# Performance work log

Measured on AMD Instinct MI355X. Metric: run time of the kernel, lower is better.

## Reference

```python
import math
import jax
import jax.numpy as jnp
from jax import lax
import numpy as np

D_MODEL = 1024
BATCH = 16
SEQ = 2048
DEPTH = 2

GRID_W = 64
CTX_LEN = 256
Q_BLOCK = 128
ROPE_THETA = 10000.0
EPS = 1e-6
N_MOD = 9

HEAD_DIM = 64
GROUP_WIDTH = D_MODEL // 4
N_HEADS_A = GROUP_WIDTH // HEAD_DIM
N_KV_A = N_HEADS_A // 2
GQA_GROUP = N_HEADS_A // N_KV_A
N_HEADS_C = GROUP_WIDTH // HEAD_DIM
DIFF_DIM = HEAD_DIM // 2
DIFF_VDIM = HEAD_DIM
GMLP_GROUPS = GROUP_WIDTH // HEAD_DIM
GMLP_GROUP_DIM = HEAD_DIM
GMLP_WIDTH = GROUP_WIDTH
CHUNK = 128
CONV_CH = GROUP_WIDTH
CONV_K = 31
D_FF = ((8 * D_MODEL // 3 + 127) // 128) * 128

IN_SPLITS = (
    N_HEADS_A * HEAD_DIM,
    N_HEADS_C * 2 * DIFF_DIM,
    N_KV_A * HEAD_DIM,
    N_KV_A * HEAD_DIM,
    N_HEADS_C * 2 * DIFF_DIM,
    N_HEADS_C * DIFF_VDIM,
    2 * GMLP_WIDTH,
    2 * CONV_CH,
)
IN_COLS = sum(IN_SPLITS)
KV_LO = IN_SPLITS[0] + IN_SPLITS[1]
KV_HI = KV_LO + sum(IN_SPLITS[2:6])


def rms_norm(x, g):
    x32 = x.astype(jnp.float32)
    y = x32 * lax.rsqrt(jnp.mean(x32 * x32, axis=-1, keepdims=True) + EPS)
    return y.astype(x.dtype) * g


def split_cols(x, sizes):
    return jnp.split(x, np.cumsum(sizes)[:-1].tolist(), axis=-1)


def adaln(cvec, w, b):
    m = jax.nn.silu(cvec) @ w + b
    return m.reshape(m.shape[:-1] + (N_MOD, 1, D_MODEL))


def modulate(h, g, mod, i):
    return rms_norm(h, g) * (1 + mod[..., i + 1, :, :]) + mod[..., i, :, :]


def swiglu(x, w_in, w_out):
    a, b = jnp.split(x @ w_in, 2, axis=-1)
    return (jax.nn.silu(a) * b) @ w_out


def axial_rope_tables(row, col, head_dim):
    quarter = head_dim // 4
    inv = ROPE_THETA ** (-jnp.arange(quarter, dtype=jnp.float32) / quarter)
    ang = jnp.concatenate([row.astype(jnp.float32)[:, None] * inv,
                           col.astype(jnp.float32)[:, None] * inv], axis=-1)
    return jnp.cos(ang), jnp.sin(ang)


def apply_rope(x, cos, sin):
    x1, x2 = jnp.split(x, 2, axis=-1)
    cos = cos.astype(x.dtype)
    sin = sin.astype(x.dtype)
    return jnp.concatenate([x1 * cos - x2 * sin, x1 * sin + x2 * cos], axis=-1)


def sweep_query_blocks(fn, q):
    n, d = q.shape[-2], q.shape[-1]
    qb = jnp.moveaxis(q.reshape(q.shape[:-2] + (n // Q_BLOCK, Q_BLOCK, d)), -3, 0)
    out = jnp.moveaxis(lax.map(fn, qb), 0, -3)
    return out.reshape(out.shape[:-3] + (n, out.shape[-1]))


def to_heads(x, n_heads, d):
    b, n, _ = x.shape
    return x.reshape(b, n, n_heads, d).transpose(0, 2, 1, 3)


def gqa_q_heads(q, g):
    b, n, _ = q.shape
    q = rms_norm(q.reshape(b, n, N_KV_A, GQA_GROUP, HEAD_DIM), g)
    return q.transpose(0, 2, 3, 1, 4)


def gqa_attend(q, k, v):
    s = jnp.einsum('bkgqd,bksd->bkgqs', q, k) * HEAD_DIM ** -0.5
    p = jax.nn.softmax(s.astype(jnp.float32), axis=-1).astype(v.dtype)
    return jnp.einsum('bkgqs,bksd->bkgqd', p, v)


def merge_gqa(o):
    b, kv, g, n, d = o.shape
    return o.transpose(0, 3, 1, 2, 4).reshape(b, n, kv * g * d)


def diff_qk_heads(x):
    b, n, _ = x.shape
    return x.reshape(b, n, N_HEADS_C, 2, DIFF_DIM).transpose(0, 2, 3, 1, 4)


def diff_lambda(lp, lam_init):
    lp = lp.astype(jnp.float32)
    return jnp.exp(jnp.sum(lp[0] * lp[1])) - jnp.exp(jnp.sum(lp[2] * lp[3])) + lam_init


def diff_attend(q, k, v, lam):
    s = jnp.einsum('bhcqd,bhcsd->bhcqs', q, k) * DIFF_DIM ** -0.5
    p = jax.nn.softmax(s.astype(jnp.float32), axis=-1)
    a = (p[:, :, 0] - lam * p[:, :, 1]).astype(v.dtype)
    return jnp.einsum('bhqs,bhsd->bhqd', a, v)


def diff_finish(o, g_sub, lam_init):
    o = rms_norm(o, g_sub) * (1.0 - lam_init)
    b, h, n, d = o.shape
    return o.transpose(0, 2, 1, 3).reshape(b, n, h * d)


def chunk_gmlp(uv, g_v, w_s, b_s):
    u, v = jnp.split(jax.nn.gelu(uv), 2, axis=-1)
    v = rms_norm(v, g_v)
    b, n, _ = v.shape
    vb = v.reshape(b, n // CHUNK, CHUNK, GMLP_GROUPS, GMLP_GROUP_DIM)
    mixed = jnp.einsum('gpq,bcqgd->bcpgd', w_s, vb) + jnp.transpose(b_s)[:, :, None]
    return u * mixed.reshape(b, n, GMLP_WIDTH)


def conformer_conv(glu_in, w_dw, b_dw, g_n):
    a, gate = jnp.split(glu_in, 2, axis=-1)
    y = a * jax.nn.sigmoid(gate)
    y = lax.conv_general_dilated(
        y, w_dw[:, None, :], window_strides=(1,), padding=[(CONV_K // 2, CONV_K // 2)],
        dimension_numbers=('NWC', 'WIO', 'NWC'), feature_group_count=CONV_CH) + b_dw
    return jax.nn.silu(rms_norm(y, g_n))


def setup_inputs(seed: int = 0) -> dict:
    key = jax.random.key(seed)
    ks = jax.random.split(key, 24)
    f32 = jnp.float32

    def nrm(k, shape, scale):
        return jax.random.normal(k, shape, f32) * scale

    return {
        "x": nrm(ks[0], (BATCH, SEQ, D_MODEL), 1.0),
        "c": nrm(ks[1], (BATCH, D_MODEL), 1.0),
        "ctx": nrm(ks[2], (BATCH, CTX_LEN, D_MODEL), 1.0),
        "c_ctx": nrm(ks[3], (D_MODEL,), 1.0),
        "w_ada": nrm(ks[4], (DEPTH, D_MODEL, N_MOD * D_MODEL), 0.5 * D_MODEL ** -0.5),
        "b_ada": nrm(ks[5], (DEPTH, N_MOD * D_MODEL), 0.02),
        "g_norm": 1.0 + nrm(ks[6], (DEPTH, 3, D_MODEL), 0.02),
        "w_ff1_in": nrm(ks[7], (DEPTH, D_MODEL, 2 * D_FF), D_MODEL ** -0.5),
        "w_ff1_out": nrm(ks[8], (DEPTH, D_FF, D_MODEL), D_FF ** -0.5),
        "w_ff2_in": nrm(ks[9], (DEPTH, D_MODEL, 2 * D_FF), D_MODEL ** -0.5),
        "w_ff2_out": nrm(ks[10], (DEPTH, D_FF, D_MODEL), D_FF ** -0.5),
        "w_in": nrm(ks[11], (DEPTH, D_MODEL, IN_COLS), D_MODEL ** -0.5),
        "w_out": nrm(ks[12], (DEPTH, D_MODEL, D_MODEL), D_MODEL ** -0.5),
        "g_q_a": 1.0 + nrm(ks[13], (DEPTH, HEAD_DIM), 0.02),
        "g_k_a": 1.0 + nrm(ks[14], (DEPTH, HEAD_DIM), 0.02),
        "lam_c": nrm(ks[15], (DEPTH, 4, DIFF_DIM), 0.1),
        "g_sub_c": 1.0 + nrm(ks[16], (DEPTH, DIFF_VDIM), 0.02),
        "g_v_b": 1.0 + nrm(ks[17], (DEPTH, GMLP_WIDTH), 0.02),
        "w_s_b": nrm(ks[18], (DEPTH, GMLP_GROUPS, CHUNK, CHUNK), CHUNK ** -0.5),
        "b_s_b": 1.0 + nrm(ks[19], (DEPTH, GMLP_GROUPS, CHUNK), 0.02),
        "w_dw_d": nrm(ks[20], (DEPTH, CONV_K, CONV_CH), CONV_K ** -0.5),
        "b_dw_d": nrm(ks[21], (DEPTH, CONV_CH), 0.02),
        "g_conv_d": 1.0 + nrm(ks[22], (DEPTH, CONV_CH), 0.02),
        "g_final": 1.0 + nrm(ks[23], (D_MODEL,), 0.02),
    }


def reference(x, c, ctx, c_ctx, w_ada, b_ada, g_norm, w_ff1_in, w_ff1_out, w_ff2_in,
              w_ff2_out, w_in, w_out, g_q_a, g_k_a, lam_c, g_sub_c, g_v_b, w_s_b, b_s_b,
              w_dw_d, b_dw_d, g_conv_d, g_final):
    n = x.shape[1]
    rows = n // GRID_W
    row = jnp.repeat(jnp.arange(rows, dtype=jnp.int32), GRID_W)
    col = jnp.tile(jnp.arange(GRID_W, dtype=jnp.int32), rows)
    cos_a, sin_a = axial_rope_tables(row, col, HEAD_DIM)
    cos_c, sin_c = axial_rope_tables(row, col, DIFF_DIM)

    h, hc = x, ctx
    for l in range(DEPTH):
        last = l == DEPTH - 1
        m = adaln(c, w_ada[l], b_ada[l])
        mc = adaln(c_ctx, w_ada[l], b_ada[l])

        h = h + 0.5 * m[..., 2, :, :] * swiglu(modulate(h, g_norm[l, 0], m, 0), w_ff1_in[l], w_ff1_out[l])
        hc = hc + 0.5 * mc[..., 2, :, :] * swiglu(modulate(hc, g_norm[l, 0], mc, 0), w_ff1_in[l], w_ff1_out[l])

        hn = modulate(h, g_norm[l, 1], m, 3)
        hcn = modulate(hc, g_norm[l, 1], mc, 3)
        qa, qc, ka, va, kc, vc, uv, glu = split_cols(hn @ w_in[l], IN_SPLITS)
        if last:
            ka_x, va_x, kc_x, vc_x = split_cols(hcn @ w_in[l, :, KV_LO:KV_HI], IN_SPLITS[2:6])
        else:
            qa_x, qc_x, ka_x, va_x, kc_x, vc_x, uv_x, glu_x = split_cols(hcn @ w_in[l], IN_SPLITS)
        ka_x = rms_norm(to_heads(ka_x, N_KV_A, HEAD_DIM), g_k_a[l])
        va_x = to_heads(va_x, N_KV_A, HEAD_DIM)
        kc_x = diff_qk_heads(kc_x)
        vc_x = to_heads(vc_x, N_HEADS_C, DIFF_VDIM)
        lam_init = 0.8 - 0.6 * math.exp(-0.3 * l)
        lam = diff_lambda(lam_c[l], lam_init)

        qa_h = apply_rope(gqa_q_heads(qa, g_q_a[l]), cos_a, sin_a)
        ka_all = jnp.concatenate(
            [apply_rope(rms_norm(to_heads(ka, N_KV_A, HEAD_DIM), g_k_a[l]), cos_a, sin_a), ka_x], axis=2)
        va_all = jnp.concatenate([to_heads(va, N_KV_A, HEAD_DIM), va_x], axis=2)
        oa = merge_gqa(sweep_query_blocks(lambda qb: gqa_attend(qb, ka_all, va_all), qa_h))

        qc_h = apply_rope(diff_qk_heads(qc), cos_c, sin_c)
        kc_all = jnp.concatenate([apply_rope(diff_qk_heads(kc), cos_c, sin_c), kc_x], axis=3)
        vc_all = jnp.concatenate([to_heads(vc, N_HEADS_C, DIFF_VDIM), vc_x], axis=2)
        oc = diff_finish(sweep_query_blocks(lambda qb: diff_attend(qb, kc_all, vc_all, lam), qc_h),
                         g_sub_c[l], lam_init)

        ob = chunk_gmlp(uv, g_v_b[l], w_s_b[l], b_s_b[l])
        od = conformer_conv(glu, w_dw_d[l], b_dw_d[l], g_conv_d[l])

        mix = jnp.concatenate([oa, oc, ob, od], axis=-1) @ w_out[l]
        h = h + m[..., 5, :, :] * mix

        if not last:
            oa_x = merge_gqa(gqa_attend(gqa_q_heads(qa_x, g_q_a[l]), ka_x, va_x))
            oc_x = diff_finish(diff_attend(diff_qk_heads(qc_x), kc_x, vc_x, lam), g_sub_c[l], lam_init)
            ob_x = chunk_gmlp(uv_x, g_v_b[l], w_s_b[l], b_s_b[l])
            od_x = conformer_conv(glu_x, w_dw_d[l], b_dw_d[l], g_conv_d[l])
            mix_x = jnp.concatenate([oa_x, oc_x, ob_x, od_x], axis=-1) @ w_out[l]
            hc = hc + mc[..., 5, :, :] * mix_x

        h = h + 0.5 * m[..., 8, :, :] * swiglu(modulate(h, g_norm[l, 2], m, 6), w_ff2_in[l], w_ff2_out[l])
        if not last:
            hc = hc + 0.5 * mc[..., 8, :, :] * swiglu(modulate(hc, g_norm[l, 2], mc, 6), w_ff2_in[l], w_ff2_out[l])

    return rms_norm(h, g_final)
```

## Files before the change

### kernel.hip

```cpp
#include <hip/hip_runtime.h>
#include <hip/hip_cooperative_groups.h>
#include <cstdint>
#include <cstdio>
#include <cmath>
namespace cg = cooperative_groups;

#ifndef N_LAUNCH_MODE
#define N_LAUNCH_MODE 1
#endif

typedef unsigned short bf16_t;
typedef short bf16x8 __attribute__((ext_vector_type(8)));
typedef short s16x4 __attribute__((ext_vector_type(4)));
typedef float f32x4 __attribute__((ext_vector_type(4)));
typedef float f32x2 __attribute__((ext_vector_type(2)));
typedef float f32x16 __attribute__((ext_vector_type(16)));
typedef unsigned u32x2 __attribute__((ext_vector_type(2)));
typedef unsigned u32x4 __attribute__((ext_vector_type(4)));
typedef __bf16 bf2_t __attribute__((ext_vector_type(2)));
#define DI __device__ __forceinline__

constexpr int D = 1024, NB = 16, SEQ = 2048, CTX = 256, NLAT = NB * SEQ, NCTX = NB * CTX, NTOK = NLAT + NCTX;
constexpr int DFF = 2816, INC = 2304, KEYS = SEQ + CTX, DEPTH = 2, MODW = 9 * D;
constexpr int NTHR = 512;
constexpr int LDS_BYTES = 135168;
constexpr float EPS = 1e-6f;

DI unsigned pk2(float a, float b) { f32x2 v = {a, b}; bf2_t r = __builtin_convertvector(v, bf2_t); return __builtin_bit_cast(unsigned, r); }
DI float bf2f(bf16_t v) { return __uint_as_float(((unsigned)v) << 16); }
DI float bflo(unsigned v) { return __uint_as_float(v << 16); }
DI float bfhi(unsigned v) { return __uint_as_float(v & 0xffff0000u); }
DI bf16_t f2bf(float a) { return (bf16_t)(pk2(a, 0.f) & 0xffffu); }
DI float silu_f(float x) { return x / (1.f + __expf(-x)); }
DI float sigmoid_f(float x) { return 1.f / (1.f + __expf(-x)); }
DI float gelu_f(float x) { float u = 1.5957691216057308f * (x + 0.044715f * x * x * x); return x / (1.f + __expf(-u)); }
DI int TID() { int t = __builtin_amdgcn_workitem_id_x(); asm volatile("" : "+v"(t)); return t; }
DI float wave_sum(float v) {
#pragma unroll
    for (int o = 32; o >= 1; o >>= 1) v += __shfl_xor(v, o);
    return v;
}

struct Params {
    const float *x, *c, *ctx, *c_ctx, *w_ada, *b_ada, *g_norm, *w_ff1_in, *w_ff1_out, *w_ff2_in, *w_ff2_out, *w_in, *w_out, *g_q_a, *g_k_a, *lam_c,
        *g_sub_c, *g_v_b, *w_s_b, *b_s_b, *w_dw_d, *b_dw_d, *g_conv_d, *g_final;
    float* out;
    bf16_t *Wff1in, *Wff1out, *Wff2in, *Wff2out, *Win, *Wout, *Ws;
    float *mods, *ropeA, *ropeC, *hc;
    bf16_t *xn, *hid, *QA, *KA, *VtA, *QC, *KC, *VtC, *U, *VN, *Y, *cat;
};

DI void sincos_d(double x, double& s, double& c) {
    double k = rint(x * 0.15915494309189535);
    double r = fma(-k, 6.283185307179586, x);
    r = fma(-k, 2.4492935982947064e-16, r);
    double r2 = r * r, as = 1.0, ac = 1.0;
#pragma unroll
    for (int n = 14; n >= 1; --n) {
        as = 1.0 - r2 / (double)((2 * n) * (2 * n + 1)) * as;
        ac = 1.0 - r2 / (double)((2 * n - 1) * (2 * n)) * ac;
    }
    s = r * as; c = ac;
}

constexpr int T_FFIN = (D / 64) * (2 * DFF / 64), T_FFOUT = (DFF / 64) * (D / 64), T_WIN = (D / 64) * (INC / 64), T_WOUT = (D / 64) * (D / 64);
constexpr int T_LAYER = 2 * T_FFIN + 2 * T_FFOUT + T_WIN + T_WOUT;
constexpr int U_TR = DEPTH * T_LAYER, U_WS = 32, U_ADA = 288, U_ROPE = 192;
constexpr int U_P0 = U_TR + U_WS + U_ADA + U_ROPE;

DI void transpose_unit(const float* src, bf16_t* dst, int K, int N, int perm, int ti, float* tile) {
    const int tn = N / 64, kt = ti / tn, nt = ti % tn, k0 = kt * 64, n0 = nt * 64;
    int sc0 = n0;
    if (perm == 1) { int t = n0 >> 8, j = n0 & 255; sc0 = j < 128 ? t * 128 + j : DFF + t * 128 + (j - 128); }
    else if (perm == 2 && n0 >= 1792) { int m = n0 - 1792, t = m >> 8, j = m & 255; sc0 = j < 128 ? 1792 + t * 128 + j : 2048 + t * 128 + (j - 128); }
    const int t = TID();
    {
        const int kk = t >> 4, c4 = (t & 15) * 4;
#pragma unroll
        for (int i = 0; i < 2; ++i) {
            const int k = kk + 32 * i;
            f32x4 v = *(const f32x4*)(src + (size_t)(k0 + k) * N + sc0 + c4);
            tile[k * 65 + c4 + 0] = v[0]; tile[k * 65 + c4 + 1] = v[1]; tile[k * 65 + c4 + 2] = v[2]; tile[k * 65 + c4 + 3] = v[3];
        }
    }
    __syncthreads();
    {
        const int n = t >> 3, k8 = (t & 7) * 8;
        u32x4 o;
        o[0] = pk2(tile[(k8 + 0) * 65 + n], tile[(k8 + 1) * 65 + n]);
        o[1] = pk2(tile[(k8 + 2) * 65 + n], tile[(k8 + 3) * 65 + n]);
        o[2] = pk2(tile[(k8 + 4) * 65 + n], tile[(k8 + 5) * 65 + n]);
        o[3] = pk2(tile[(k8 + 6) * 65 + n], tile[(k8 + 7) * 65 + n]);
        *(u32x4*)(dst + (size_t)(n0 + n) * K + k0 + k8) = o;
    }
    __syncthreads();
}

DI void phase_prologue(const Params& p, char* smem) {
    const int t = TID();
    for (int u = blockIdx.x; u < U_P0; u += gridDim.x) {
        if (u < U_TR) {
            const int l = u / T_LAYER; int r = u % T_LAYER;
            const float* src; bf16_t* dst; int K, N, perm;
            if (r < T_FFIN) { src = p.w_ff1_in + (size_t)l * D * 2 * DFF; dst = p.Wff1in + (size_t)l * D * 2 * DFF; K = D; N = 2 * DFF; perm = 1; }
            else if ((r -= T_FFIN) < T_FFOUT) { src = p.w_ff1_out + (size_t)l * D * DFF; dst = p.Wff1out + (size_t)l * D * DFF; K = DFF; N = D; perm = 0; }
            else if ((r -= T_FFOUT) < T_FFIN) { src = p.w_ff2_in + (size_t)l * D * 2 * DFF; dst = p.Wff2in + (size_t)l * D * 2 * DFF; K = D; N = 2 * DFF; perm = 1; }
            else if ((r -= T_FFIN) < T_FFOUT) { src = p.w_ff2_out + (size_t)l * D * DFF; dst = p.Wff2out + (size_t)l * D * DFF; K = DFF; N = D; perm = 0; }
            else if ((r -= T_FFOUT) < T_WIN) { src = p.w_in + (size_t)l * D * INC; dst = p.Win + (size_t)l * D * INC; K = D; N = INC; perm = 2; }
            else { r -= T_WIN; src = p.w_out + (size_t)l * D * D; dst = p.Wout + (size_t)l * D * D; K = D; N = D; perm = 0; }
            transpose_unit(src, dst, K, N, perm, r, (float*)smem);
        } else if (u < U_TR + U_WS) {
            const int e0 = (u - U_TR) * 4096 + t * 8;
            f32x4 a = *(const f32x4*)(p.w_s_b + e0), b = *(const f32x4*)(p.w_s_b + e0 + 4);
            u32x4 o; o[0] = pk2(a[0], a[1]); o[1] = pk2(a[2], a[3]); o[2] = pk2(b[0], b[1]); o[3] = pk2(b[2], b[3]);
            *(u32x4*)(p.Ws + e0) = o;
        } else if (u < U_TR + U_WS + U_ADA) {
            const int uu = u - U_TR - U_WS, l = uu / 144, col0 = (uu % 144) * 64;
            float* s = (float*)smem;
            float* red = s + 17 * 1024;
            for (int i = t; i < 17 * 1024; i += NTHR) { const int r = i >> 10, k = i & 1023; const float v = r < 16 ? p.c[r * D + k] : p.c_ctx[k]; s[i] = silu_f(v); }
            __syncthreads();
            const int col = t & 63, ks = t >> 6;
            float acc[17];
#pragma unroll
            for (int r = 0; r < 17; ++r) acc[r] = 0.f;
            const float* w = p.w_ada + (size_t)l * D * MODW + (size_t)(ks * 128) * MODW + col0 + col;
            for (int k = 0; k < 128; ++k) {
                const float wv = w[(size_t)k * MODW];
#pragma unroll
                for (int r = 0; r < 17; ++r) acc[r] += s[r * 1024 + ks * 128 + k] * wv;
            }
#pragma unroll
            for (int r = 0; r < 17; ++r) red[(ks * 17 + r) * 64 + col] = acc[r];
            __syncthreads();
            for (int i = t; i < 17 * 64; i += NTHR) {
                const int r = i >> 6, cc = i & 63; float sum = 0.f;
#pragma unroll
                for (int q = 0; q < 8; ++q) sum += red[(q * 17 + r) * 64 + cc];
                p.mods[((size_t)l * 17 + r) * MODW + col0 + cc] = sum + p.b_ada[(size_t)l * MODW + col0 + cc];
            }
            __syncthreads();
        } else {
            const int e = (u - U_TR - U_WS - U_ADA) * 512 + t;
            const int pos = e / 48, j = e % 48, row = pos >> 6, col = pos & 63;
            float ang; float* dst;
            if (j < 32) { const float inv = exp2f(-(float)(j & 15) * (13.287712379549449f / 16.f)); ang = (float)(j < 16 ? row : col) * inv; dst = p.ropeA + ((size_t)pos * 32 + j) * 2; }
            else { const int jj = j - 32; const float inv = exp2f(-(float)(jj & 7) * (13.287712379549449f / 8.f)); ang = (float)(jj < 8 ? row : col) * inv; dst = p.ropeC + ((size_t)pos * 16 + jj) * 2; }
            double sn, cs; sincos_d((double)ang, sn, cs);
            dst[0] = (float)cs; dst[1] = (float)sn;
        }
    }
}

template <bool FINAL>
DI void phase_norm(const Params& p, const float* lat, const float* cx, const float* g, const float* mods_l, int mi, int nrows) {
    const int wid = TID() >> 6, lane = TID() & 63;
    for (int u = blockIdx.x; u < nrows / 8; u += gridDim.x) {
        const int row = u * 8 + wid;
        const float* src = row < NLAT ? lat + (size_t)row * D : cx + (size_t)(row - NLAT) * D;
        const int mb = row < NLAT ? row / SEQ : 16;
        f32x4 v[4]; float ss = 0.f;
#pragma unroll
        for (int i = 0; i < 4; ++i) { v[i] = *(const f32x4*)(src + i * 256 + lane * 4); ss += v[i][0] * v[i][0] + v[i][1] * v[i][1] + v[i][2] * v[i][2] + v[i][3] * v[i][3]; }
        ss = wave_sum(ss);
        const float rstd = rsqrtf(ss * (1.f / D) + EPS);
        if (FINAL) {
#pragma unroll
            for (int i = 0; i < 4; ++i) { const int col = i * 256 + lane * 4; const f32x4 gv = *(const f32x4*)(g + col); *(f32x4*)(p.out + (size_t)row * D + col) = v[i] * rstd * gv; }
        } else {
            const float* sh = mods_l + (size_t)mb * MODW + mi * D; const float* scl = sh + D;
#pragma unroll
            for (int i = 0; i < 4; ++i) {
                const int col = i * 256 + lane * 4;
                const f32x4 gv = *(const f32x4*)(g + col), sv = *(const f32x4*)(scl + col), bv = *(const f32x4*)(sh + col);
                const f32x4 o = v[i] * rstd * gv * (1.f + sv) + bv;
                u32x2 w; w[0] = pk2(o[0], o[1]); w[1] = pk2(o[2], o[3]);
                *(u32x2*)(p.xn + (size_t)row * D + col) = w;
            }
        }
    }
}

constexpr int BM = 256, BK = 64, HALF = 128, HT = HALF * BK, NXCD = 8, WGM = 8;
DI int lds_byte(int r, int c) { const int st = (r >> 4) * 2 + (c >> 5), rr = r & 15, cc = c & 31, ob = rr * 64 + cc * 2; return st * 1024 + (ob ^ (((ob >> 9) & 1) << 5)); }
DI void stage_rc(int b, int& R, int& C) { const int st = b / 1024, sb = b % 1024, swz = sb ^ (((sb >> 9) & 1) << 5); R = (st >> 1) * 16 + swz / 64; C = (st & 1) * 32 + (swz % 64) / 2; }

#define LAS __attribute__((address_space(3)))
constexpr int HTB = HALF * BK * 2;
DI void gemm_tile(const bf16_t* A, const bf16_t* Bt, int K, int brow, int bcol, f32x4 (&acc)[2][2][4][2], LAS unsigned char* lds) {
    const int tid = TID(), wid = __builtin_amdgcn_readfirstlane(tid >> 6), lane = tid & 63, wr = wid >> 2, wc = wid & 3, fr = lane & 15, fq = lane >> 4;
    const int nt = K / BK;
    unsigned voff[2];
#pragma unroll
    for (int i = 0; i < 2; ++i) { int R, C; stage_rc(tid * 16 + i * 8192, R, C); voff[i] = (unsigned)(R * K + C) * 2u; }
    const size_t kstep = (size_t)(BK * 2), hstep = (size_t)HALF * K * 2;
    const unsigned ldsw = (unsigned)wid * 1024u;
    const int aoff = lds_byte(wr * 64 + fr, fq * 8), boff = lds_byte(wc * 32 + fr, fq * 8);
#define SA(b, h) (((b) * 2 + (h)) * HTB)
#define SB(b, h) ((4 + (b) * 2 + (h)) * HTB)
#define STAGE(bufoff, gbase) do { _Pragma("unroll") for (int _i = 0; _i < 2; ++_i) \
        __builtin_amdgcn_global_load_lds((const unsigned*)((const char*)(gbase) + voff[_i]), (LAS unsigned*)(lds + (bufoff) + ldsw + _i * 8192), 16, 0, 0); } while (0)
#define LDA(dst, b, h) do { _Pragma("unroll") for (int m = 0; m < 4; ++m) _Pragma("unroll") for (int k = 0; k < 2; ++k) dst[m][k] = *(const LAS bf16x8*)(lds + SA(b, h) + aoff + m * 2048 + k * 1024); } while (0)
#define LDB(dst, b, h) do { _Pragma("unroll") for (int n = 0; n < 2; ++n) _Pragma("unroll") for (int k = 0; k < 2; ++k) dst[n][k] = *(const LAS bf16x8*)(lds + SB(b, h) + boff + n * 2048 + k * 1024); } while (0)
#define MMA(ai, bj, At_, Bt_) do { __builtin_amdgcn_s_setprio(1); _Pragma("unroll") for (int m = 0; m < 4; ++m) _Pragma("unroll") for (int n = 0; n < 2; ++n) _Pragma("unroll") for (int k = 0; k < 2; ++k) \
        acc[ai][bj][m][n] = __builtin_amdgcn_mfma_f32_16x16x32_bf16(Bt_[n][k], At_[m][k], acc[ai][bj][m][n], 0, 0, 0); __builtin_amdgcn_s_setprio(0); } while (0)
#define WAIT_V(n) asm volatile("s_waitcnt vmcnt(" #n ")" ::: "memory")
#define WAIT_L(n) asm volatile("s_waitcnt lgkmcnt(" #n ")" ::: "memory")
#define BAR __builtin_amdgcn_s_barrier()
#define SCHED __builtin_amdgcn_sched_barrier(0)
#pragma unroll
    for (int a = 0; a < 2; ++a)
#pragma unroll
        for (int b = 0; b < 2; ++b)
#pragma unroll
            for (int m = 0; m < 4; ++m)
#pragma unroll
                for (int n = 0; n < 2; ++n) acc[a][b][m][n] = (f32x4){0.f, 0.f, 0.f, 0.f};
    bf16x8 At[4][2], B0[2][2], B1[2][2];
    const char* cA = (const char*)A + (size_t)brow * K * 2; const char* cB = (const char*)Bt + (size_t)bcol * K * 2;
    STAGE(SB(0, 0), cB); STAGE(SA(0, 0), cA); STAGE(SB(0, 1), cB + hstep); STAGE(SA(0, 1), cA + hstep);
    if (wr == 1) BAR;
    WAIT_V(4); BAR;
    STAGE(SB(1, 0), cB + kstep); STAGE(SA(1, 0), cA + kstep); STAGE(SB(1, 1), cB + hstep + kstep);
    WAIT_V(6); BAR;
    for (int t = 0; t < nt - 2; t += 2) {
        const char* a1 = cA + (size_t)(t + 1) * kstep; const char* a2 = cA + (size_t)(t + 2) * kstep; const char* b2 = cB + (size_t)(t + 2) * kstep;
        const char* a3 = a2 + kstep; const char* b3 = b2 + kstep;
        LDB(B0, 0, 0); SCHED; LDA(At, 0, 0); STAGE(SA(1, 1), a1 + hstep);
        WAIT_L(8); BAR; WAIT_L(0); MMA(0, 0, At, B0); BAR; SCHED;
        LDB(B1, 0, 1); STAGE(SB(0, 0), b2);
        BAR; WAIT_L(0); MMA(0, 1, At, B1); BAR;
        LDA(At, 0, 1); STAGE(SA(0, 0), a2);
        BAR; WAIT_L(0); MMA(1, 0, At, B0); BAR; SCHED;
        STAGE(SB(0, 1), b2 + hstep);
        WAIT_V(6); BAR; MMA(1, 1, At, B1); BAR;
        LDB(B0, 1, 0); SCHED; LDA(At, 1, 0); STAGE(SA(0, 1), a2 + hstep);
        WAIT_L(8); BAR; WAIT_L(0); MMA(0, 0, At, B0); BAR; SCHED;
        LDB(B1, 1, 1); STAGE(SB(1, 0), b3);
        BAR; WAIT_L(0); MMA(0, 1, At, B1); BAR;
        LDA(At, 1, 1); STAGE(SA(1, 0), a3);
        BAR; WAIT_L(0); MMA(1, 0, At, B0); BAR; SCHED;
        STAGE(SB(1, 1), b3 + hstep);
        WAIT_V(6); BAR; MMA(1, 1, At, B1); BAR;
    }
    { LDB(B0, 0, 0); LDA(At, 0, 0); STAGE(SA(1, 1), cA + (size_t)(nt - 1) * kstep + hstep);
      BAR; WAIT_L(0); MMA(0, 0, At, B0); BAR;
      LDB(B1, 0, 1); BAR; WAIT_L(0); MMA(0, 1, At, B1); BAR;
      LDA(At, 0, 1); WAIT_V(4); BAR; WAIT_L(0); MMA(1, 0, At, B0); MMA(1, 1, At, B1); BAR; }
    { LDB(B0, 1, 0); LDA(At, 1, 0); WAIT_V(2); BAR; WAIT_L(0); MMA(0, 0, At, B0); BAR;
      LDB(B1, 1, 1); WAIT_V(0); BAR; WAIT_L(0); MMA(0, 1, At, B1); BAR;
      LDA(At, 1, 1); BAR; WAIT_L(0); MMA(1, 0, At, B0); MMA(1, 1, At, B1); BAR; }
    if (wr == 0) BAR;
}

DI void tile_order(int L, int nM, int nN, int& pm, int& pn) {
    const int nwg = nM * nN; int wgid = L;
    { const int q = nwg / NXCD, r = nwg % NXCD, xcd = wgid % NXCD, off = wgid / NXCD; wgid = (xcd < r ? xcd * (q + 1) : r * (q + 1) + (xcd - r) * q) + off; }
    const int nig = WGM * nN, gid = wgid / nig, fm = gid * WGM, gsz = (nM - fm) < WGM ? (nM - fm) : WGM;
    pm = fm + ((wgid % nig) % gsz); pn = (wgid % nig) / gsz;
}

struct EpiSwiglu {
    bf16_t* hid;
    DI void operator()(f32x4 (&acc)[2][2][4][2], int pm, int pn, char* smem) const {
        const int wid = TID() >> 6, lane = TID() & 63, wr = wid >> 2, wc = wid & 3, fr = lane & 15, fq = lane >> 4;
#pragma unroll
        for (int ai = 0; ai < 2; ++ai)
#pragma unroll
            for (int m = 0; m < 4; ++m) {
                const int row = pm * BM + ai * HALF + wr * 64 + m * 16 + fr;
#pragma unroll
                for (int n = 0; n < 2; ++n) {
                    const f32x4 a = acc[ai][0][m][n], b = acc[ai][1][m][n];
                    u32x2 w; w[0] = pk2(silu_f(a[0]) * b[0], silu_f(a[1]) * b[1]); w[1] = pk2(silu_f(a[2]) * b[2], silu_f(a[3]) * b[3]);
                    *(u32x2*)(hid + (size_t)row * DFF + pn * 128 + wc * 32 + n * 16 + fq * 4) = w;
                }
            }
    }
};
struct EpiResid {
    const float *lat_in, *cx_in; float *lat_out, *cx_out; const float* gate; float gs;
    DI void operator()(f32x4 (&acc)[2][2][4][2], int pm, int pn, char* smem) const {
        const int wid = TID() >> 6, lane = TID() & 63, wr = wid >> 2, wc = wid & 3, fr = lane & 15, fq = lane >> 4;
        const int row0 = pm * BM; const bool islat = row0 < NLAT;
        const size_t base = (size_t)(islat ? row0 : row0 - NLAT) * D + (size_t)(wr * 64 + fr) * D + pn * BM + wc * 32 + fq * 4;
        const float* in = (islat ? lat_in : cx_in) + base;
        float* out = (islat ? lat_out : cx_out) + base;
        const float* gt = gate + (size_t)(islat ? row0 / SEQ : 16) * MODW + pn * BM + wc * 32 + fq * 4;
        f32x4 gv[2][2];
#pragma unroll
        for (int bj = 0; bj < 2; ++bj)
#pragma unroll
            for (int n = 0; n < 2; ++n) gv[bj][n] = *(const f32x4*)(gt + bj * HALF + n * 16) * gs;
#pragma unroll
        for (int ai = 0; ai < 2; ++ai)
#pragma unroll
            for (int m = 0; m < 4; ++m) {
                const size_t ro = (size_t)(ai * HALF + m * 16) * D;
                f32x4 hv[2][2];
#pragma unroll
                for (int bj = 0; bj < 2; ++bj)
#pragma unroll
                    for (int n = 0; n < 2; ++n) hv[bj][n] = *(const f32x4*)(in + ro + bj * HALF + n * 16);
#pragma unroll
                for (int bj = 0; bj < 2; ++bj)
#pragma unroll
                    for (int n = 0; n < 2; ++n) *(f32x4*)(out + ro + bj * HALF + n * 16) = hv[bj][n] + gv[bj][n] * acc[ai][bj][m][n];
                if (m & 1) __builtin_amdgcn_sched_barrier(0);
            }
    }
};
constexpr int TS = 257;
struct EpiProj {
    const Params* pp; int l;
    DI void operator()(f32x4 (&acc)[2][2][4][2], int pm, int pn, char* smem) const {
        const Params& p = *pp;
        float* T = (float*)smem;
        const int tid = TID(), wid = tid >> 6, lane = tid & 63, wr = wid >> 2, wc = wid & 3, fr = lane & 15, fq = lane >> 4;
#pragma unroll
        for (int ai = 0; ai < 2; ++ai) {
            __syncthreads();
#pragma unroll
            for (int bj = 0; bj < 2; ++bj)
#pragma unroll
                for (int m = 0; m < 4; ++m)
#pragma unroll
                    for (int n = 0; n < 2; ++n)
#pragma unroll
                        for (int j = 0; j < 4; ++j) T[(wr * 64 + m * 16 + fr) * TS + bj * HALF + wc * 32 + n * 16 + fq * 4 + j] = acc[ai][bj][m][n][j];
            __syncthreads();
            const int rl = tid & 127, seg = tid >> 7, grow = pm * BM + ai * HALF + rl;
            const bool islat = grow < NLAT;
            const int b = islat ? grow / SEQ : (grow - NLAT) / CTX;
            const int pos = islat ? grow % SEQ : SEQ + (grow - NLAT) % CTX;
            const float* xr = T + rl * TS + seg * 64;
            if (pn == 0 || (pn == 2 && seg < 2)) {
                const float* g = (pn == 0 ? p.g_q_a : p.g_k_a) + l * 64;
                bf16_t* dst = pn == 0 ? p.QA + ((size_t)(b * 4 + seg) * KEYS + pos) * 64 : p.KA + ((size_t)(b * 2 + seg) * KEYS + pos) * 64;
                float ss = 0.f;
                for (int i = 0; i < 64; ++i) ss += xr[i] * xr[i];
                const float rstd = rsqrtf(ss * (1.f / 64.f) + EPS);
                const float* rp = p.ropeA + (size_t)(islat ? pos : 0) * 64;
                for (int i0 = 0; i0 < 32; i0 += 8) {
                    float o1[8], o2[8];
#pragma unroll
                    for (int i = 0; i < 8; ++i) {
                        const float a = xr[i0 + i] * rstd * g[i0 + i], bb = xr[i0 + i + 32] * rstd * g[i0 + i + 32];
                        float cs = 1.f, sn = 0.f;
                        if (islat) { cs = rp[(i0 + i) * 2]; sn = rp[(i0 + i) * 2 + 1]; }
                        o1[i] = a * cs - bb * sn; o2[i] = a * sn + bb * cs;
                    }
                    u32x4 w1, w2;
#pragma unroll
                    for (int i = 0; i < 4; ++i) { w1[i] = pk2(o1[2 * i], o1[2 * i + 1]); w2[i] = pk2(o2[2 * i], o2[2 * i + 1]); }
                    *(u32x4*)(dst + i0) = w1; *(u32x4*)(dst + 32 + i0) = w2;
                }
            } else if (pn == 1 || pn == 3) {
                bf16_t* base = (pn == 1 ? p.QC : p.KC);
                const float* rp = p.ropeC + (size_t)(islat ? pos : 0) * 32;
#pragma unroll
                for (int mp = 0; mp < 2; ++mp) {
                    bf16_t* dst = base + ((size_t)((b * 4 + seg) * 2 + mp) * KEYS + pos) * 32;
                    for (int i0 = 0; i0 < 16; i0 += 8) {
                        float o1[8], o2[8];
#pragma unroll
                        for (int i = 0; i < 8; ++i) {
                            const float a = xr[mp * 32 + i0 + i], bb = xr[mp * 32 + i0 + i + 16];
                            float cs = 1.f, sn = 0.f;
                            if (islat) { cs = rp[(i0 + i) * 2]; sn = rp[(i0 + i) * 2 + 1]; }
                            o1[i] = a * cs - bb * sn; o2[i] = a * sn + bb * cs;
                        }
                        u32x4 w1, w2;
#pragma unroll
                        for (int i = 0; i < 4; ++i) { w1[i] = pk2(o1[2 * i], o1[2 * i + 1]); w2[i] = pk2(o2[2 * i], o2[2 * i + 1]); }
                        *(u32x4*)(dst + i0) = w1; *(u32x4*)(dst + 16 + i0) = w2;
                    }
                }
            } else if (pn == 2 || pn == 4) {
                bf16_t* dst = pn == 2 ? p.VtA + ((size_t)(b * 2 + (seg - 2)) * 64) * KEYS + pos : p.VtC + ((size_t)(b * 4 + seg) * 64) * KEYS + pos;
                for (int d = 0; d < 64; ++d) dst[(size_t)d * KEYS] = f2bf(xr[d]);
            } else if (pn == 5) {
                bf16_t* dst = p.U + (size_t)grow * 256 + seg * 64;
                for (int i0 = 0; i0 < 64; i0 += 8) {
                    u32x4 w;
#pragma unroll
                    for (int i = 0; i < 4; ++i) w[i] = pk2(gelu_f(xr[i0 + 2 * i]), gelu_f(xr[i0 + 2 * i + 1]));
                    *(u32x4*)(dst + i0) = w;
                }
            } else if (pn == 6) {
                const float* xrow = T + rl * TS; float ss = 0.f;
                for (int i = 0; i < 256; ++i) { const float gv = gelu_f(xrow[i]); ss += gv * gv; }
                const float rstd = rsqrtf(ss * (1.f / 256.f) + EPS);
                const float* g = p.g_v_b + l * 256 + seg * 64;
                bf16_t* dst = p.VN + (size_t)grow * 256 + seg * 64;
                for (int i0 = 0; i0 < 64; i0 += 8) {
                    u32x4 w;
#pragma unroll
                    for (int i = 0; i < 4; ++i) w[i] = pk2(gelu_f(xr[i0 + 2 * i]) * rstd * g[i0 + 2 * i], gelu_f(xr[i0 + 2 * i + 1]) * rstd * g[i0 + 2 * i + 1]);
                    *(u32x4*)(dst + i0) = w;
                }
            } else {
                if (seg < 2) {
                    const float* gr = xr + 128;
                    bf16_t* dst = p.Y + (size_t)grow * 256 + (pn - 7) * 128 + seg * 64;
                    for (int i0 = 0; i0 < 64; i0 += 8) {
                        u32x4 w;
#pragma unroll
                        for (int i = 0; i < 4; ++i) w[i] = pk2(xr[i0 + 2 * i] * sigmoid_f(gr[i0 + 2 * i]), xr[i0 + 2 * i + 1] * sigmoid_f(gr[i0 + 2 * i + 1]));
                        *(u32x4*)(dst + i0) = w;
                    }
                }
            }
        }
        __syncthreads();
    }
};

template <class Epi>
DI void phase_gemm(const bf16_t* A, const bf16_t* Bt, int M, int N, int K, const Epi& epi, char* smem) {
    const int nM = M / BM, nN = N / BM, nwg = nM * nN;
    for (int L = blockIdx.x; L < nwg; L += gridDim.x) {
        int pm, pn; tile_order(L, nM, nN, pm, pn);
        f32x4 acc[2][2][4][2];
        gemm_tile(A, Bt, K, pm * BM, pn * BM, acc, (LAS unsigned char*)smem);
        epi(acc, pm, pn, smem);
    }
}

constexpr int VROW = 144;
template <int DQK>
DI void attn_core(const bf16_t* Q, const bf16_t* Kg, const bf16_t* Vt, int qpos0, int key_lo, int nkt, float sc, f32x16 (&O)[2], char* smem) {
    constexpr int KROW = DQK * 2 + 16, KBUF = 64 * KROW, VBUF = 64 * VROW, NKS = DQK / 16;
    char* kb_[2] = {smem, smem + KBUF};
    char* vb_[2] = {smem + 2 * KBUF, smem + 2 * KBUF + VBUF};
    const int tid = TID(), lane = tid & 63, wid = tid >> 6, r = lane & 31, h = lane >> 5;
    bf16x8 qf[NKS];
#pragma unroll
    for (int ks = 0; ks < NKS; ++ks) qf[ks] = *(const bf16x8*)(Q + (size_t)(qpos0 + wid * 32 + r) * DQK + ks * 16 + 8 * h);
#pragma unroll
    for (int i = 0; i < 16; ++i) { O[0][i] = 0.f; O[1][i] = 0.f; }
    float m_run = -1e30f, l_run = 0.f;
    constexpr int KCH = DQK / 8;
    const bool kact = tid < 64 * KCH;
    const int kkey = tid / KCH, kch = tid % KCH, vd = tid >> 3, vch = tid & 7;
    u32x4 kreg = {0, 0, 0, 0}, vreg;
    auto gload = [&](int t) {
        const int key0 = key_lo + t * 64;
        if (kact) kreg = *(const u32x4*)(Kg + (size_t)(key0 + kkey) * DQK + kch * 8);
        vreg = *(const u32x4*)(Vt + (size_t)vd * KEYS + key0 + vch * 8);
    };
    auto lstore = [&](int bsel) {
        if (kact) *(u32x4*)(kb_[bsel] + kkey * KROW + kch * 16) = kreg;
        *(u32x4*)(vb_[bsel] + vd * VROW + vch * 16) = vreg;
    };
    __syncthreads();
    gload(0); lstore(0);
    __syncthreads();
    for (int t = 0; t < nkt; ++t) {
        const int cur = t & 1;
        if (t + 1 < nkt) gload(t + 1);
        const char* kb = kb_[cur]; const char* vb = vb_[cur];
#pragma unroll
        for (int kk = 0; kk < 2; ++kk) {
            f32x16 s;
#pragma unroll
            for (int i = 0; i < 16; ++i) s[i] = 0.f;
#pragma unroll
            for (int ks = 0; ks < NKS; ++ks) {
                const bf16x8 kf = *(const bf16x8*)(kb + (kk * 32 + r) * KROW + ks * 32 + 16 * h);
                s = __builtin_amdgcn_mfma_f32_32x32x16_bf16(kf, qf[ks], s, 0, 0, 0);
            }
            float mx = s[0];
#pragma unroll
            for (int i = 1; i < 16; ++i) mx = fmaxf(mx, s[i]);
            mx = fmaxf(mx, __shfl_xor(mx, 32));
            const float m_new = fmaxf(m_run, mx * sc);
            const float alpha = __builtin_amdgcn_exp2f(m_run - m_new);
            m_run = m_new;
            float ps = 0.f;
#pragma unroll
            for (int i = 0; i < 16; ++i) { s[i] = __builtin_amdgcn_exp2f(s[i] * sc - m_new); ps += s[i]; }
            l_run = l_run * alpha + ps;
#pragma unroll
            for (int i = 0; i < 16; ++i) { O[0][i] *= alpha; O[1][i] *= alpha; }
#pragma unroll
            for (int st = 0; st < 2; ++st) {
                u32x4 pw;
#pragma unroll
                for (int i = 0; i < 4; ++i) pw[i] = pk2(s[8 * st + 2 * i], s[8 * st + 2 * i + 1]);
                const bf16x8 pf = __builtin_bit_cast(bf16x8, pw);
#pragma unroll
                for (int dt = 0; dt < 2; ++dt) {
                    const char* vp = vb + (dt * 32 + r) * VROW + (kk * 32 + 16 * st + 4 * h) * 2;
                    const u32x2 lo = *(const u32x2*)vp, hi = *(const u32x2*)(vp + 16);
                    u32x4 vw = {lo[0], lo[1], hi[0], hi[1]};
                    O[dt] = __builtin_amdgcn_mfma_f32_32x32x16_bf16(__builtin_bit_cast(bf16x8, vw), pf, O[dt], 0, 0, 0);
                }
            }
        }
        if (t + 1 < nkt) lstore(cur ^ 1);
        __syncthreads();
    }
    const float lt = l_run + __shfl_xor(l_run, 32);
    const float inv = 1.f / lt;
#pragma unroll
    for (int i = 0; i < 16; ++i) { O[0][i] *= inv; O[1][i] *= inv; }
}

DI void store_OT(const f32x16 (&O)[2], bf16_t* dst  , int h) {
#pragma unroll
    for (int dt = 0; dt < 2; ++dt)
#pragma unroll
        for (int gq = 0; gq < 4; ++gq) {
            u32x2 w; w[0] = pk2(O[dt][4 * gq], O[dt][4 * gq + 1]); w[1] = pk2(O[dt][4 * gq + 2], O[dt][4 * gq + 3]);
            *(u32x2*)(dst + dt * 32 + 8 * gq + 4 * h) = w;
        }
}

DI void attn_unit(const Params& p, int l, int uidx, bool isC, int nqb, char* smem) {
    const int qb = uidx % nqb, bh = uidx / nqb, head = bh & 3, b = bh >> 2;
    const int lane = TID() & 63, wid = TID() >> 6, r = lane & 31, h = lane >> 5;
    const int qpos0 = qb < 8 ? qb * 256 : SEQ, key_lo = qb < 8 ? 0 : SEQ, nkt = qb < 8 ? KEYS / 64 : CTX / 64;
    const int qpos = qpos0 + wid * 32 + r;
    const size_t grow = qpos < SEQ ? (size_t)b * SEQ + qpos : (size_t)NLAT + b * CTX + (qpos - SEQ);
    if (!isC) {
        f32x16 O[2];
        attn_core<64>(p.QA + (size_t)(b * 4 + head) * KEYS * 64, p.KA + (size_t)(b * 2 + (head >> 1)) * KEYS * 64, p.VtA + (size_t)(b * 2 + (head >> 1)) * 64 * KEYS,
                      qpos0, key_lo, nkt, 0.125f * 1.4426950408889634f, O, smem);
        store_OT(O, p.cat + grow * D + head * 64, h);
    } else {
        const float lam_init = 0.8f - 0.6f * __expf(-0.3f * (float)l);
        float d0 = 0.f, d1 = 0.f;
        const float* lp = p.lam_c + l * 128;
        for (int i = 0; i < 32; ++i) { d0 += lp[i] * lp[32 + i]; d1 += lp[64 + i] * lp[96 + i]; }
        const float lam = __expf(d0) - __expf(d1) + lam_init;
        const bf16_t* Vt = p.VtC + (size_t)(b * 4 + head) * 64 * KEYS;
        f32x16 O0[2], O1[2];
        attn_core<32>(p.QC + (size_t)((b * 4 + head) * 2 + 0) * KEYS * 32, p.KC + (size_t)((b * 4 + head) * 2 + 0) * KEYS * 32, Vt, qpos0, key_lo, nkt,
                      0.17677669529663687f * 1.4426950408889634f, O0, smem);
        attn_core<32>(p.QC + (size_t)((b * 4 + head) * 2 + 1) * KEYS * 32, p.KC + (size_t)((b * 4 + head) * 2 + 1) * KEYS * 32, Vt, qpos0, key_lo, nkt,
                      0.17677669529663687f * 1.4426950408889634f, O1, smem);
        float ss = 0.f;
#pragma unroll
        for (int dt = 0; dt < 2; ++dt)
#pragma unroll
            for (int i = 0; i < 16; ++i) { const float v = O0[dt][i] - lam * O1[dt][i]; O0[dt][i] = v; ss += v * v; }
        ss += __shfl_xor(ss, 32);
        const float rstd = rsqrtf(ss * (1.f / 64.f) + EPS) * (1.f - lam_init);
        const float* g = p.g_sub_c + l * 64;
#pragma unroll
        for (int dt = 0; dt < 2; ++dt)
#pragma unroll
            for (int i = 0; i < 16; ++i) O0[dt][i] *= rstd * g[dt * 32 + 8 * (i >> 2) + 4 * h + (i & 3)];
        store_OT(O0, p.cat + grow * D + 256 + head * 64, h);
    }
}

DI void gmlp_unit(const Params& p, int l, int uidx, char* smem) {
    const int g = uidx & 3, c = uidx >> 2, tid = TID(), lane = tid & 63, wid = tid >> 6, fr = lane & 15, fq = lane >> 4;
    bf16_t* vT = (bf16_t*)smem;
    constexpr int VS = 136;
    __syncthreads();
    {
        const int q = tid >> 2, d0 = (tid & 3) * 16;
        const bf16_t* src = p.VN + (size_t)(c * 128 + q) * 256 + g * 64 + d0;
        const bf16x8 a = *(const bf16x8*)src, bb = *(const bf16x8*)(src + 8);
#pragma unroll
        for (int j = 0; j < 8; ++j) { vT[(d0 + j) * VS + q] = (bf16_t)a[j]; vT[(d0 + 8 + j) * VS + q] = (bf16_t)bb[j]; }
    }
    __syncthreads();
    f32x4 acc[4];
#pragma unroll
    for (int n = 0; n < 4; ++n) acc[n] = (f32x4){0.f, 0.f, 0.f, 0.f};
    const bf16_t* wrow = p.Ws + ((size_t)(l * 4 + g) * 128 + wid * 16 + fr) * 128;
#pragma unroll
    for (int ks = 0; ks < 4; ++ks) {
        const bf16x8 af = *(const bf16x8*)(wrow + ks * 32 + fq * 8);
#pragma unroll
        for (int n = 0; n < 4; ++n) {
            const bf16x8 bfv = *(const bf16x8*)(vT + (n * 16 + fr) * VS + ks * 32 + fq * 8);
            acc[n] = __builtin_amdgcn_mfma_f32_16x16x32_bf16(bfv, af, acc[n], 0, 0, 0);
        }
    }
    const int prow = wid * 16 + fr; const size_t grow = (size_t)c * 128 + prow;
    const float bias = p.b_s_b[(l * 4 + g) * 128 + prow];
#pragma unroll
    for (int n = 0; n < 4; ++n) {
        const int col = g * 64 + n * 16 + fq * 4;
        const u32x2 uu = *(const u32x2*)(p.U + grow * 256 + col);
        u32x2 w;
        w[0] = pk2(bflo(uu[0]) * (acc[n][0] + bias), bfhi(uu[0]) * (acc[n][1] + bias));
        w[1] = pk2(bflo(uu[1]) * (acc[n][2] + bias), bfhi(uu[1]) * (acc[n][3] + bias));
        *(u32x2*)(p.cat + grow * D + 512 + col) = w;
    }
}

DI void conv_unit(const Params& p, int l, int uidx, char* smem) {
    const int tid = TID(), lane = tid & 63, wid = tid >> 6;
    bf16_t* yin = (bf16_t*)smem;
    float* co = (float*)(smem + 94 * 256 * 2);
    const int row0 = uidx * 64;
    int s0, s1;
    if (row0 < NLAT) { s0 = (row0 / SEQ) * SEQ; s1 = s0 + SEQ; } else { s0 = NLAT + ((row0 - NLAT) / CTX) * CTX; s1 = s0 + CTX; }
    __syncthreads();
    for (int i = tid; i < 94 * 32; i += NTHR) {
        const int rr = i >> 5, ch8 = (i & 31) * 8, gr = row0 - 15 + rr;
        u32x4 v = {0, 0, 0, 0};
        if (gr >= s0 && gr < s1) v = *(const u32x4*)(p.Y + (size_t)gr * 256 + ch8);
        *(u32x4*)(yin + rr * 256 + ch8) = v;
    }
    __syncthreads();
    {
        const int ch = tid & 255, th = tid >> 8;
        float w[31];
#pragma unroll
        for (int k = 0; k < 31; ++k) w[k] = p.w_dw_d[(size_t)(l * 31 + k) * 256 + ch];
        const float bias = p.b_dw_d[l * 256 + ch];
        for (int i = th * 32; i < th * 32 + 32; ++i) {
            float a = bias;
#pragma unroll
            for (int k = 0; k < 31; ++k) a += w[k] * bf2f(yin[(i + k) * 256 + ch]);
            co[i * 256 + ch] = a;
        }
    }
    __syncthreads();
#pragma unroll
    for (int j = 0; j < 8; ++j) {
        const int tk = wid * 8 + j;
        const f32x4 v = *(const f32x4*)(co + tk * 256 + lane * 4);
        const float ss = wave_sum(v[0] * v[0] + v[1] * v[1] + v[2] * v[2] + v[3] * v[3]);
        const float rstd = rsqrtf(ss * (1.f / 256.f) + EPS);
        const f32x4 g = *(const f32x4*)(p.g_conv_d + l * 256 + lane * 4);
        u32x2 w; w[0] = pk2(silu_f(v[0] * rstd * g[0]), silu_f(v[1] * rstd * g[1])); w[1] = pk2(silu_f(v[2] * rstd * g[2]), silu_f(v[3] * rstd * g[3]));
        *(u32x2*)(p.cat + (size_t)(row0 + tk) * D + 768 + lane * 4) = w;
    }
}

DI void phase_mixers(const Params& p, int l, bool withctx, char* smem) {
    const int nqb = withctx ? 9 : 8;
    const int nC = NB * 4 * nqb, nA = nC, nG = (withctx ? NTOK : NLAT) / 128 * 4, nV = (withctx ? NTOK : NLAT) / 64;
    const int total = nC + nA + nG + nV;
    for (int u = blockIdx.x; u < total; u += gridDim.x) {
        asm volatile("" : "+s"(l));
        if (u < nC) attn_unit(p, l, u, true, nqb, smem);
        else if (u < nC + nA) attn_unit(p, l, u - nC, false, nqb, smem);
        else if (u < nC + nA + nG) gmlp_unit(p, l, u - nC - nA, smem);
        else conv_unit(p, l, u - nC - nA - nG, smem);
    }
}

constexpr int PH_PER_LAYER = 10, N_PHASES = 1 + DEPTH * PH_PER_LAYER + 1;

typedef const __attribute__((address_space(4))) Params* KParamsPtr;
__global__ void __launch_bounds__(NTHR) mega(Params p_unused, int ph_lo, int ph_hi) {
    extern __shared__ __attribute__((aligned(16))) char smem[];
    for (int ph = ph_lo; ph < ph_hi; ++ph) {
        if (ph > ph_lo) cg::this_grid().sync();
        KParamsPtr kp = (KParamsPtr)__builtin_amdgcn_kernarg_segment_ptr();
        asm volatile("" : "+s"(kp));
        const Params& p = *(const Params*)kp;
        if (ph == 0) { phase_prologue(p, smem); continue; }
        if (ph == N_PHASES - 1) { phase_norm<true>(p, p.out, p.hc, p.g_final, nullptr, 0, NLAT); continue; }
        const int l = (ph - 1) / PH_PER_LAYER, s = (ph - 1) % PH_PER_LAYER;
        const bool last = l == DEPTH - 1;
        const float* mods_l = p.mods + (size_t)l * 17 * MODW;
        const bool first = (l == 0 && s <= 2);
        const float* lat_in = first ? p.x : p.out;
        const float* cx_in = first ? p.ctx : p.hc;
        if (s == 0 || s == 3 || s == 7) {
            const int j = s == 0 ? 0 : (s == 3 ? 1 : 2);
            phase_norm<false>(p, lat_in, cx_in, p.g_norm + (l * 3 + j) * D, mods_l, 3 * j, (s == 7 && last) ? NLAT : NTOK);
        } else if (s == 1 || s == 8) {
            EpiSwiglu e{p.hid};
            phase_gemm(p.xn, (s == 1 ? p.Wff1in : p.Wff2in) + (size_t)l * D * 2 * DFF, (s == 8 && last) ? NLAT : NTOK, 2 * DFF, D, e, smem);
        } else if (s == 2 || s == 6 || s == 9) {
            const bf16_t* A = s == 6 ? p.cat : p.hid;
            const bf16_t* Bt = s == 2 ? p.Wff1out + (size_t)l * D * DFF : (s == 9 ? p.Wff2out + (size_t)l * D * DFF : p.Wout + (size_t)l * D * D);
            const int K = s == 6 ? D : DFF, gi = s == 2 ? 2 : (s == 6 ? 5 : 8);
            EpiResid e{lat_in, cx_in, p.out, p.hc, mods_l + gi * D, s == 6 ? 1.0f : 0.5f};
            phase_gemm(A, Bt, (s != 2 && last) ? NLAT : NTOK, D, K, e, smem);
        } else if (s == 4) {
            EpiProj e{&p, l}; phase_gemm(p.xn, p.Win + (size_t)l * D * INC, NTOK, INC, D, e, smem);
        } else {
            phase_mixers(p, l, !last, smem);
        }
    }
}

extern "C" void kernel_launch(void* const* d_in, const int* in_sizes, int n_in, void* d_out, int out_size, void* d_ws, size_t ws_size, hipStream_t stream) {
    static int grid = 0;
    if (grid == 0) {
        int dev = 0, cus = 0, per_cu = 0;
        hipGetDevice(&dev);
        hipDeviceGetAttribute(&cus, hipDeviceAttributeMultiprocessorCount, dev);
        if (hipFuncSetAttribute((const void*)mega, hipFuncAttributeMaxDynamicSharedMemorySize, LDS_BYTES) != hipSuccess) fprintf(stderr, "hipFuncSetAttribute failed\n");
        if (hipOccupancyMaxActiveBlocksPerMultiprocessor(&per_cu, (const void*)mega, NTHR, LDS_BYTES) != hipSuccess || per_cu < 1) { fprintf(stderr, "occupancy query: %d\n", per_cu); per_cu = 1; }
        (void)hipGetLastError();
        grid = cus * per_cu;
        fprintf(stderr, "grid = %d (cus %d per_cu %d) ws_size %zu\n", grid, cus, per_cu, ws_size);
    }
    Params p{};
    const float** pin = (const float**)&p;
    for (int i = 0; i < 24; ++i) pin[i] = (const float*)d_in[i];
    p.out = (float*)d_out;
    char* w = (char*)d_ws; size_t off = 0;
    auto take = [&](size_t bytes) { char* r = w + off; off += (bytes + 255) & ~(size_t)255; return r; };
    p.Wff1in = (bf16_t*)take((size_t)DEPTH * D * 2 * DFF * 2);
    p.Wff1out = (bf16_t*)take((size_t)DEPTH * D * DFF * 2);
    p.Wff2in = (bf16_t*)take((size_t)DEPTH * D * 2 * DFF * 2);
    p.Wff2out = (bf16_t*)take((size_t)DEPTH * D * DFF * 2);
    p.Win = (bf16_t*)take((size_t)DEPTH * D * INC * 2);
    p.Wout = (bf16_t*)take((size_t)DEPTH * D * D * 2);
    p.Ws = (bf16_t*)take((size_t)DEPTH * 4 * 128 * 128 * 2);
    p.mods = (float*)take((size_t)DEPTH * 17 * MODW * 4);
    p.ropeA = (float*)take((size_t)SEQ * 32 * 2 * 4);
    p.ropeC = (float*)take((size_t)SEQ * 16 * 2 * 4);
    p.hc = (float*)take((size_t)NCTX * D * 4);
    p.xn = (bf16_t*)take((size_t)NTOK * D * 2);
    p.cat = p.xn;
    p.hid = (bf16_t*)take((size_t)NTOK * DFF * 2);
    {
        char* q = (char*)p.hid; size_t o2 = 0;
        auto take2 = [&](size_t bytes) { char* r = q + o2; o2 += (bytes + 255) & ~(size_t)255; return r; };
        p.QA = (bf16_t*)take2((size_t)NB * 4 * KEYS * 64 * 2);
        p.KA = (bf16_t*)take2((size_t)NB * 2 * KEYS * 64 * 2);
        p.VtA = (bf16_t*)take2((size_t)NB * 2 * 64 * KEYS * 2);
        p.QC = (bf16_t*)take2((size_t)NB * 4 * 2 * KEYS * 32 * 2);
        p.KC = (bf16_t*)take2((size_t)NB * 4 * 2 * KEYS * 32 * 2);
        p.VtC = (bf16_t*)take2((size_t)NB * 4 * 64 * KEYS * 2);
        p.U = (bf16_t*)take2((size_t)NTOK * 256 * 2);
        p.VN = (bf16_t*)take2((size_t)NTOK * 256 * 2);
        p.Y = (bf16_t*)take2((size_t)NTOK * 256 * 2);
    }
    if (off > ws_size) { fprintf(stderr, "workspace too small: need %zu have %zu\n", off, ws_size); return; }
#if N_LAUNCH_MODE == 1
    int lo = 0, hi = N_PHASES;
    void* args[] = {&p, &lo, &hi};
    hipError_t e = hipLaunchCooperativeKernel((const void*)mega, dim3(grid), dim3(NTHR), args, LDS_BYTES, stream);
    if (e != hipSuccess) fprintf(stderr, "cooperative launch failed: %s (grid %d)\n", hipGetErrorString(e), grid);
#else
    for (int ph = 0; ph < N_PHASES; ++ph) hipLaunchKernelGGL(mega, dim3(grid), dim3(NTHR), LDS_BYTES, stream, p, ph, ph + 1);
#endif
}
```

Before: 5.713 ms.

## Replace cooperative grid sync with hierarchical per-XCD atomic barrier

Replaces cg::this_grid().sync() between phases with a two-level barrier: blocks first arrive on a counter for their own XCD, and the last arriver on each XCD then joins a top-level counter across XCDs. Block counts per XCD are found at startup by atomic registration, and the first phase boundary still uses the cooperative grid sync so that registration has finished. The aim is to cut cross-die atomic traffic and wait time at the roughly twenty phase boundaries. The cost is an extra memset launch, added complexity, and timeout and spin-cap escape paths that could silently break correctness if they fire. It also adds a PROBE_PH debug hook that is off by default.

```diff
diff --git a/kernel.hip b/kernel.hip
--- a/kernel.hip
+++ b/kernel.hip
@@ -48,6 +48,7 @@
     bf16_t *Wff1in, *Wff1out, *Wff2in, *Wff2out, *Win, *Wout, *Ws;
     float *mods, *ropeA, *ropeC, *hc;
     bf16_t *xn, *hid, *QA, *KA, *VtA, *QC, *KC, *VtC, *U, *VN, *Y, *cat;
+    unsigned* bar;
 };
 
 DI void sincos_d(double x, double& s, double& c) {
@@ -649,13 +650,82 @@
     }
 }
 
+#define XB_TMO      128
+#define XB_XCNT(j)  (256  + 64 * (j))
+#define XB_XSUB(j)  (1280 + 64 * (j))
+#define XB_XGEN(j)  (2304 + 64 * (j))
+#define XB_TOP      3328
+#define XB_TOPGEN   3392
+#define XCD_BAR_WORDS 3456
+#define XB_SPIN_CAP (1u << 22)
+DI unsigned xb_ld(unsigned* p) { return __hip_atomic_load(p, __ATOMIC_RELAXED, __HIP_MEMORY_SCOPE_AGENT); }
+DI unsigned xb_add(unsigned* p, unsigned v) { return __hip_atomic_fetch_add(p, v, __ATOMIC_RELAXED, __HIP_MEMORY_SCOPE_AGENT); }
+DI unsigned xb_xcc_id() { return (unsigned)__builtin_amdgcn_s_getreg((3 << 11) | 20) & 0xFu; }
+#define XB_SPIN(cond, bar) do { unsigned _sp = 0; while (cond) { __builtin_amdgcn_s_sleep(1); \
+    if ((++_sp & 255u) == 0u) { if (xb_ld(&(bar)[XB_TMO])) break; if (_sp > XB_SPIN_CAP) { atomicAdd(&(bar)[XB_TMO], 1u); break; } } } } while (0)
+DI void xcd_barrier_complete(unsigned* bar, unsigned x, unsigned& nloc, unsigned& nx) {
+    const unsigned G = gridDim.x;
+    unsigned sum, cnt, mine, sp = 0u;
+    for (;;) {
+        sum = 0u; cnt = 0u; mine = 0u;
+#pragma unroll
+        for (unsigned j = 0; j < 16; ++j) { const unsigned c = xb_ld(&bar[XB_XCNT(j)]); sum += c; cnt += (c > 0u) ? 1u : 0u; mine = (j == x) ? c : mine; }
+        if (sum == G) break;
+        __builtin_amdgcn_s_sleep(1);
+        if ((++sp & 255u) == 0u) { if (xb_ld(&bar[XB_TMO])) break; if (sp > XB_SPIN_CAP) { atomicAdd(&bar[XB_TMO], 1u); break; } }
+    }
+    nloc = mine > 0u ? mine : 1u; nx = cnt > 0u ? cnt : 1u;
+}
+DI void xcd_barrier(unsigned* bar, volatile LAS unsigned* st) {
+    asm volatile("s_waitcnt vmcnt(0)" ::: "memory");
+    __syncthreads();
+    if (__builtin_amdgcn_workitem_id_x() == 0) {
+        __builtin_amdgcn_s_waitcnt(0);
+        const unsigned x = xb_xcc_id();
+        unsigned nloc = st[0], nx = st[1];
+        if (nloc == 0u) { xcd_barrier_complete(bar, x, nloc, nx); st[0] = nloc; st[1] = nx; }
+        const unsigned old = xb_add(&bar[XB_XSUB(x)], 1u);
+        const unsigned gen = old / nloc;
+        if (old + 1u == (gen + 1u) * nloc) {
+            __builtin_amdgcn_fence(__ATOMIC_RELEASE, "agent");
+            asm volatile("s_waitcnt vmcnt(0)" ::: "memory");
+            const unsigned og = xb_add(&bar[XB_TOP], 1u);
+            const unsigned tg = og / nx;
+            if (og + 1u == (tg + 1u) * nx) xb_add(&bar[XB_TOPGEN], 1u);
+            else XB_SPIN(xb_ld(&bar[XB_TOPGEN]) == tg, bar);
+            __builtin_amdgcn_fence(__ATOMIC_ACQUIRE, "agent");
+            xb_add(&bar[XB_XGEN(x)], 1u);
+            asm volatile("s_waitcnt vmcnt(0)" ::: "memory");
+        } else {
+            XB_SPIN(xb_ld(&bar[XB_XGEN(x)]) == gen, bar);
+            __builtin_amdgcn_fence(__ATOMIC_ACQUIRE, "agent");
+            asm volatile("s_waitcnt vmcnt(0)" ::: "memory");
+        }
+    }
+    __syncthreads();
+}
+
 constexpr int PH_PER_LAYER = 10, N_PHASES = 1 + DEPTH * PH_PER_LAYER + 1;
 
 typedef const __attribute__((address_space(4))) Params* KParamsPtr;
 __global__ void __launch_bounds__(NTHR) mega(Params p_unused, int ph_lo, int ph_hi) {
     extern __shared__ __attribute__((aligned(16))) char smem[];
-    for (int ph = ph_lo; ph < ph_hi; ++ph) {
-        if (ph > ph_lo) cg::this_grid().sync();
+    volatile LAS unsigned* xst = (volatile LAS unsigned*)(smem + LDS_BYTES - 16);
+    if (ph_hi - ph_lo > 1) {
+        if (__builtin_amdgcn_workitem_id_x() == 0) {
+            xst[0] = 0u; xst[1] = 0u;
+            KParamsPtr kp0 = (KParamsPtr)__builtin_amdgcn_kernarg_segment_ptr();
+            (void)xb_add(&kp0->bar[XB_XCNT(xb_xcc_id())], 1u);
+        }
+        __syncthreads();
+    }
+#ifndef PROBE_PH
+#define PROBE_PH -1
+#endif
+    for (int it = ph_lo; it < ph_hi + (PROBE_PH >= 0 ? 1 : 0); ++it) {
+        const int ph = (PROBE_PH >= 0 && it > PROBE_PH) ? it - 1 : it;
+        if (it == ph_lo + 1) cg::this_grid().sync();
+        else if (it > ph_lo) { KParamsPtr kpb = (KParamsPtr)__builtin_amdgcn_kernarg_segment_ptr(); asm volatile("" : "+s"(kpb)); xcd_barrier(kpb->bar, xst); }
         KParamsPtr kp = (KParamsPtr)__builtin_amdgcn_kernarg_segment_ptr();
         asm volatile("" : "+s"(kp));
         const Params& p = *(const Params*)kp;
@@ -715,6 +785,7 @@
     p.mods = (float*)take((size_t)DEPTH * 17 * MODW * 4);
     p.ropeA = (float*)take((size_t)SEQ * 32 * 2 * 4);
     p.ropeC = (float*)take((size_t)SEQ * 16 * 2 * 4);
+    p.bar = (unsigned*)take((size_t)XCD_BAR_WORDS * 4);
     p.hc = (float*)take((size_t)NCTX * D * 4);
     p.xn = (bf16_t*)take((size_t)NTOK * D * 2);
     p.cat = p.xn;
@@ -734,6 +805,7 @@
     }
     if (off > ws_size) { fprintf(stderr, "workspace too small: need %zu have %zu\n", off, ws_size); return; }
 #if N_LAUNCH_MODE == 1
+    if (hipMemsetAsync(p.bar, 0, (size_t)XCD_BAR_WORDS * 4, stream) != hipSuccess) fprintf(stderr, "memset of barrier words failed\n");
     int lo = 0, hi = N_PHASES;
     void* args[] = {&p, &lo, &hi};
     hipError_t e = hipLaunchCooperativeKernel((const void*)mega, dim3(grid), dim3(NTHR), args, LDS_BYTES, stream);
```

After: 5.297 ms. 7.3% less time.
